# Kernel tuning notes

Measured on AMD Instinct MI355X. Metric: run time of the kernel, lower is better.

Reference implementation:

```python
import jax, jax.numpy as jnp
from jax import lax
import numpy as np

D_MODEL = 1024
BATCH = 16
SEQ = 256
DEPTH = 2
DEC_BATCH = 2
DEC_SEQ = 2048
PAST_LEN = 256

GRID_W = 64
EPS = 1e-6
N_AB = (DEPTH + 1) // 2
N_C = DEPTH // 2
MLA_HEADS = 8
Q_RANK = 256
KV_RANK = 256
NOPE_DIM = 64
ROPE_DIM = 32
V_DIM = 64
ROPE_THETA = 10000.0
Q_BLOCK = 128
SSD_HEADS = 8
SSD_GROUPS = 2
SSD_HPG = SSD_HEADS // SSD_GROUPS
SSD_HEAD_DIM = 64
SSD_STATE = 128
D_SSD = SSD_HEADS * SSD_HEAD_DIM
CONV_W = 5
CONV_CH = D_SSD + 2 * SSD_GROUPS * SSD_STATE
CHUNK = 128
IN_SPLITS = (Q_RANK, KV_RANK, ROPE_DIM, D_SSD, CONV_CH, SSD_HEADS, SSD_HEADS)
IN_AB = sum(IN_SPLITS)
OUT_AB = MLA_HEADS * V_DIM + D_SSD
POOL_WINDOWS = (2, 4, 8, 16)
POOL_GC = D_MODEL // len(POOL_WINDOWS)
D_FF = ((8 * D_MODEL + 3 * 256 - 1) // (3 * 256)) * 256


def rmsnorm(x, g):
    xf = x.astype(jnp.float32)
    y = xf * lax.rsqrt(jnp.mean(xf * xf, axis=-1, keepdims=True) + EPS)
    return (y * g.astype(jnp.float32)).astype(x.dtype)


def split_last(x, sizes):
    idx = np.cumsum(np.array(sizes))[:-1].tolist()
    return jnp.split(x, idx, axis=-1)


def modulation(cvec, w_mod, b_mod):
    m = jnp.expand_dims(jax.nn.silu(cvec) @ w_mod + b_mod, -2)
    return split_last(m, (D_MODEL,) * 6)


def modulate(x, g, shift, scale):
    return rmsnorm(x, g) * (1 + scale) + shift


def axial_rope_tables(n_tokens):
    rows = n_tokens // GRID_W
    row = jnp.repeat(jnp.arange(rows, dtype=jnp.float32), GRID_W)
    col = jnp.tile(jnp.arange(GRID_W, dtype=jnp.float32), rows)
    half = ROPE_DIM // 2
    inv_freq = jnp.power(ROPE_THETA, -jnp.arange(0, half, 2, dtype=jnp.float32) / half)
    ang = jnp.concatenate([row[:, None] * inv_freq, col[:, None] * inv_freq], axis=-1)
    return jnp.cos(ang), jnp.sin(ang)


def apply_rope(x, cos, sin):
    xf = x.astype(jnp.float32)
    x1, x2 = xf[..., : ROPE_DIM // 2], xf[..., ROPE_DIM // 2:]
    return jnp.concatenate([x1 * cos - x2 * sin, x1 * sin + x2 * cos], axis=-1).astype(x.dtype)


def ab_project(h, w_in, q_norm, w_uq, kv_norm):
    b, L, _ = h.shape
    cq, ckv, k_pe, z, xbc, dt_f, dt_b = split_last(h @ w_in, IN_SPLITS)
    q = (rmsnorm(cq, q_norm) @ w_uq).reshape(b, L, MLA_HEADS, NOPE_DIM + ROPE_DIM)
    return q[..., :NOPE_DIM], q[..., NOPE_DIM:], rmsnorm(ckv, kv_norm), k_pe, z, xbc, dt_f, dt_b


def mla_expand_kv(ckv_n, w_ukv):
    b, L, _ = ckv_n.shape
    kv = (ckv_n @ w_ukv).reshape(b, L, MLA_HEADS, NOPE_DIM + V_DIM)
    return kv[..., :NOPE_DIM], kv[..., NOPE_DIM:]


def mla_attend(q_nope, q_pe, k_nope, k_pe, v):
    b, lq, h, _ = q_nope.shape
    nb = lq // Q_BLOCK
    scale = (NOPE_DIM + ROPE_DIM) ** -0.5

    def block(qs):
        qn, qp = qs
        s = jnp.einsum('bqhd,bkhd->bhqk', qn, k_nope) + jnp.einsum('bqhr,bkr->bhqk', qp, k_pe)
        p = jax.nn.softmax(s.astype(jnp.float32) * scale, axis=-1)
        return jnp.einsum('bhqk,bkhd->bqhd', p.astype(v.dtype), v)

    qn_b = q_nope.reshape(b, nb, Q_BLOCK, h, NOPE_DIM).transpose(1, 0, 2, 3, 4)
    qp_b = q_pe.reshape(b, nb, Q_BLOCK, h, ROPE_DIM).transpose(1, 0, 2, 3, 4)
    out = lax.map(block, (qn_b, qp_b))
    return out.transpose(1, 0, 2, 3, 4).reshape(b, lq, h * V_DIM)


def dwconv_centred(x, w, bias):
    y = lax.conv_general_dilated(x, w[:, None, :], window_strides=(1,),
                                 padding=[(CONV_W // 2, CONV_W // 2)],
                                 dimension_numbers=('NWC', 'WIO', 'NWC'),
                                 feature_group_count=x.shape[-1])
    return y + bias


def ssd_chunked(x, dt, A, Bm, Cm, h0):
    b, L, g, hg, p = x.shape
    n = Bm.shape[-1]
    nc = L // CHUNK
    f32 = jnp.float32
    dtf = dt.astype(f32)
    xdt = (x.astype(f32) * dtf[..., None]).reshape(b, nc, CHUNK, g, hg, p)
    a = (dtf * A.astype(f32)).reshape(b, nc, CHUNK, g, hg)
    Bc = Bm.astype(f32).reshape(b, nc, CHUNK, g, n)
    Cc = Cm.astype(f32).reshape(b, nc, CHUNK, g, n)
    acum = jnp.cumsum(a, axis=2)
    seg = acum[:, :, :, None] - acum[:, :, None, :]
    lower = jnp.tril(jnp.ones((CHUNK, CHUNK), dtype=bool))[:, :, None, None]
    decay = jnp.where(lower, jnp.exp(jnp.where(lower, seg, 0.0)), 0.0)
    cb = jnp.einsum('bcign,bcjgn->bcijg', Cc, Bc)
    y_diag = jnp.einsum('bcijg,bcijgh,bcjghp->bcighp', cb, decay, xdt)
    decay_end = jnp.exp(acum[:, :, -1:] - acum)
    chunk_states = jnp.einsum('bcjgn,bcjgh,bcjghp->bcghpn', Bc, decay_end, xdt)
    chunk_decay = jnp.exp(acum[:, :, -1])

    def step(h, inp):
        s, d = inp
        return d[..., None, None] * h + s, h

    h_final, h_prev = lax.scan(step, h0.astype(f32),
                               (jnp.moveaxis(chunk_states, 1, 0), jnp.moveaxis(chunk_decay, 1, 0)))
    h_prev = jnp.moveaxis(h_prev, 0, 1)
    y_off = jnp.einsum('bcign,bcghpn,bcigh->bcighp', Cc, h_prev, jnp.exp(acum))
    y = (y_diag + y_off).reshape(b, L, g, hg, p)
    return y.astype(x.dtype), h_final.astype(x.dtype)


def ssd_mixer(z, xbc, dt_f, dt_b, conv_w, conv_b, dt_bias_f, dt_bias_b, a_log_f, a_log_b,
              d_skip, norm_g, h0_f, h0_b):
    b, L, _ = z.shape
    xbc = jax.nn.silu(dwconv_centred(xbc, conv_w, conv_b))
    xs, Bm, Cm = split_last(xbc, (D_SSD, SSD_GROUPS * SSD_STATE, SSD_GROUPS * SSD_STATE))
    xs = xs.reshape(b, L, SSD_GROUPS, SSD_HPG, SSD_HEAD_DIM)
    Bm = Bm.reshape(b, L, SSD_GROUPS, SSD_STATE)
    Cm = Cm.reshape(b, L, SSD_GROUPS, SSD_STATE)

    def run_dir(dt_raw, dt_bias, a_log, h0, reverse):
        dt = jax.nn.softplus((dt_raw + dt_bias).astype(jnp.float32)).reshape(b, L, SSD_GROUPS, SSD_HPG)
        A = -jnp.exp(a_log.astype(jnp.float32)).reshape(SSD_GROUPS, SSD_HPG)
        xd, dd, Bd, Cd = xs, dt, Bm, Cm
        if reverse:
            xd, dd, Bd, Cd = jnp.flip(xd, 1), jnp.flip(dd, 1), jnp.flip(Bd, 1), jnp.flip(Cd, 1)
        y, hN = ssd_chunked(xd, dd, A, Bd, Cd,
                            h0.reshape(b, SSD_GROUPS, SSD_HPG, SSD_HEAD_DIM, SSD_STATE))
        if reverse:
            y = jnp.flip(y, 1)
        return y, hN.reshape(b, SSD_HEADS, SSD_HEAD_DIM, SSD_STATE)

    y_f, h_f = run_dir(dt_f, dt_bias_f, a_log_f, h0_f, False)
    y_b, h_b = run_dir(dt_b, dt_bias_b, a_log_b, h0_b, True)
    y = y_f + y_b + d_skip.reshape(SSD_GROUPS, SSD_HPG)[..., None] * xs
    y = y.reshape(b, L, D_SSD) * jax.nn.silu(z)
    y = rmsnorm(y.reshape(b, L, SSD_GROUPS, D_SSD // SSD_GROUPS),
                norm_g.reshape(SSD_GROUPS, D_SSD // SSD_GROUPS)).reshape(b, L, D_SSD)
    return y, h_f, h_b


def pool_mixer(h, w_pool, pool_scale):
    b, L, d = h.shape
    hf = h.astype(jnp.float32)
    cs = jnp.concatenate([jnp.zeros((b, 1, d), jnp.float32), jnp.cumsum(hf, axis=1)], axis=1)
    t = np.arange(L)
    outs = []
    for gi, w in enumerate(POOL_WINDOWS):
        lo = np.clip(t - w // 2, 0, L)
        hi = np.clip(t + w // 2, 0, L)
        cnt = jnp.asarray((hi - lo).astype(np.float32))[None, :, None]
        csg = cs[..., gi * POOL_GC:(gi + 1) * POOL_GC]
        mean = (jnp.take(csg, jnp.asarray(hi), axis=1) - jnp.take(csg, jnp.asarray(lo), axis=1)) / cnt
        outs.append(mean - hf[..., gi * POOL_GC:(gi + 1) * POOL_GC])
    pooled = jnp.stack(outs, axis=2).astype(h.dtype)
    out = jnp.einsum('blgc,gcd->blgd', pooled, w_pool).reshape(b, L, d)
    return out * pool_scale


def swiglu(h, w_gate, w_up, w_down):
    return (jax.nn.silu(h @ w_gate) * (h @ w_up)) @ w_down


def setup_inputs(seed: int = 0) -> dict:
    key = jax.random.key(seed)
    ks = jax.random.split(key, 40)
    nrm = jax.random.normal
    D = D_MODEL
    dt0 = jnp.exp(jax.random.uniform(ks[14], (N_AB, SSD_HEADS), minval=np.log(1e-3), maxval=np.log(1e-1)))
    dt1 = jnp.exp(jax.random.uniform(ks[15], (N_AB, SSD_HEADS), minval=np.log(1e-3), maxval=np.log(1e-1)))
    return {
        "x_prompt": nrm(ks[0], (BATCH, SEQ, D), jnp.float32),
        "x_sample": nrm(ks[1], (DEC_BATCH, DEC_SEQ, D), jnp.float32),
        "c": nrm(ks[2], (DEC_BATCH, D), jnp.float32),
        "cache_mla_ckv": nrm(ks[3], (DEC_BATCH, N_AB, PAST_LEN, KV_RANK), jnp.float32),
        "cache_mla_krope": nrm(ks[4], (DEC_BATCH, N_AB, PAST_LEN, ROPE_DIM), jnp.float32),
        "state_ssd_fwd": 0.1 * nrm(ks[5], (DEC_BATCH, N_AB, SSD_HEADS, SSD_HEAD_DIM, SSD_STATE), jnp.float32),
        "state_ssd_bwd": 0.1 * nrm(ks[6], (DEC_BATCH, N_AB, SSD_HEADS, SSD_HEAD_DIM, SSD_STATE), jnp.float32),
        "c_ctx": nrm(ks[7], (D,), jnp.float32),
        "w_mod": 0.5 * D ** -0.5 * nrm(ks[8], (DEPTH, D, 6 * D), jnp.float32),
        "b_mod": 0.01 * nrm(ks[9], (DEPTH, 6 * D), jnp.float32),
        "norm_pre_mix": 1.0 + 0.05 * nrm(ks[10], (DEPTH, D), jnp.float32),
        "norm_post_mix": 1.0 + 0.05 * nrm(ks[11], (DEPTH, D), jnp.float32),
        "norm_pre_ffn": 1.0 + 0.05 * nrm(ks[12], (DEPTH, D), jnp.float32),
        "norm_post_ffn": 1.0 + 0.05 * nrm(ks[13], (DEPTH, D), jnp.float32),
        "w_in_ab": D ** -0.5 * nrm(ks[16], (N_AB, D, IN_AB), jnp.float32),
        "q_norm": 1.0 + 0.05 * nrm(ks[17], (N_AB, Q_RANK), jnp.float32),
# ... rest of the reference not shown
```

## Files before the change

kernel.hip:

```cpp
#include <hip/hip_runtime.h>
#include <hip/hip_cooperative_groups.h>
#include <stdint.h>
#include <stdio.h>
namespace cg = cooperative_groups;

#ifndef SINGLE_LAUNCH
#define SINGLE_LAUNCH 1
#endif

typedef __attribute__((ext_vector_type(8))) short bf16x8;
typedef __attribute__((ext_vector_type(4))) float f32x4;
typedef unsigned short bf16_t;

#define DEVI __device__ __forceinline__

constexpr size_t OFF_WIN   = 0;
constexpr size_t OFF_WUQ   = OFF_WIN   + (size_t)2176*1024*2;
constexpr size_t OFF_WUKV  = OFF_WUQ   + (size_t)768*256*2;
constexpr size_t OFF_WOUT  = OFF_WUKV  + (size_t)1024*256*2;
constexpr size_t OFF_WPOOL = OFF_WOUT  + (size_t)1024*1024*2;
constexpr size_t OFF_WGU   = OFF_WPOOL + (size_t)4*256*256*2;
constexpr size_t OFF_WDN   = OFF_WGU   + (size_t)2*5632*1024*2;
constexpr size_t OFF_MOD   = OFF_WDN   + (size_t)2*1024*2816*2;
constexpr size_t OFF_R1    = OFF_MOD   + (size_t)2*3*6144*4;
// ... 310 lines not shown
          __builtin_amdgcn_s_setprio(1); \
          _Pragma("unroll") for (int i = 0; i < 4; ++i) \
            _Pragma("unroll") for (int j = 0; j < 4; ++j) acc[h * 4 + i][j] = mfma16(af[i], bfr[j], acc[h * 4 + i][j]); \
          __builtin_amdgcn_s_setprio(0); \
          __builtin_amdgcn_sched_barrier(0); \
        } \
      } }
  G8_LOAD(gA, gB)
  G8_WRITE(0)
  G8_LOAD1(gA + 128, gB + 128)
  __syncthreads();
  const int nk = K >> 6;
  for (;;) {
    f32x4 acc[8][4];
#pragma unroll
    for (int i = 0; i < 8; ++i)
#pragma unroll
      for (int j = 0; j < 4; ++j) acc[i][j] = (f32x4){0.f, 0.f, 0.f, 0.f};
    const int tn = t + gridDim.x;
    const bool have_next = tn < T;
    const char *nA = gA, *nB = gB;
    int nm0 = 0, nn0 = 0, nctx = 0;
    if (have_next) {
      const TileInfo tj = tf(tn);
      nA = (const char*)tj.a;
      nB = (const char*)tj.b;
      nm0 = tj.m0; nn0 = tj.n0; nctx = tj.ctx;
    }
#pragma unroll 1
    for (int kt = 0; kt < nk; kt += 2) {
      {
        const bool wrap = (kt + 2 >= nk);
        const char* pa = wrap ? nA : gA + ((kt + 2) << 7);
        const char* pb = wrap ? nB : gB + ((kt + 2) << 7);
        G8_LOAD(pa, pb)
        G8_COMPUTE(0)
        G8_WRITE1(1)
        __syncthreads();
      }
      {
        const bool wrap = (kt + 3 >= nk);
        const char* pa = wrap ? nA + 128 : gA + ((kt + 3) << 7);
        const char* pb = wrap ? nB + 128 : gB + ((kt + 3) << 7);
        G8_LOAD1(pa, pb)
        G8_COMPUTE(1)
        G8_WRITE(0)
        __syncthreads();
      }
    }
#pragma unroll
    for (int i = 0; i < 8; ++i)
#pragma unroll
      for (int j = 0; j < 4; j += 2)
        epi(ctx, m0 + wr * 128 + i * 16 + lg * 4, n0 + wc * 64 + j * 16 + lr, acc[i][j], acc[i][j + 1]);
    if (!have_next) break;
    t = tn; gA = nA; gB = nB; m0 = nm0; n0 = nn0; ctx = nctx;
  }
}

DEVI void tile_mn(int t, int nM, int nN, int& m, int& n) {
  int id = swz_tile(t, nM * nN);
  int per = 8 * nN;
  int gq = id / per, rem = id - gq * per;
  int gsz = min(8, nM - gq * 8);
  m = gq * 8 + rem % gsz;
  n = rem / gsz;
}

NOINL void gemv_tile(const P& p, int t) {
  char* smem = g_smem + VB * 73728;
  const int tid = opaque_tid();
  float* sv = (float*)smem;
  float* red = sv + 3072;
  const int l = t / 192, n0 = (t % 192) * 32;
  for (int i = tid; i < 3072; i += 256) {
    int v = i >> 10, k = i & 1023;
    float cv = (v == 0) ? p.c_ctx[k] : p.c[(v - 1) * 1024 + k];
    sv[i] = cv / (1.f + expf(-cv));
  }
  __syncthreads();
  const int cgp = tid & 7, ks = tid >> 3;
  const float* w = p.w_mod + (size_t)l * 1024 * 6144 + n0 + cgp * 4;
  float a0[4] = {0, 0, 0, 0}, a1[4] = {0, 0, 0, 0}, a2[4] = {0, 0, 0, 0};
#pragma unroll 16
  for (int kk = 0; kk < 32; ++kk) {
    const int k = ks * 32 + kk;
    const float4 wv = *(const float4*)(w + (size_t)k * 6144);
    const float s0 = sv[k], s1 = sv[1024 + k], s2 = sv[2048 + k];
    a0[0] += s0 * wv.x; a0[1] += s0 * wv.y; a0[2] += s0 * wv.z; a0[3] += s0 * wv.w;
    a1[0] += s1 * wv.x; a1[1] += s1 * wv.y; a1[2] += s1 * wv.z; a1[3] += s1 * wv.w;
    a2[0] += s2 * wv.x; a2[1] += s2 * wv.y; a2[2] += s2 * wv.z; a2[3] += s2 * wv.w;
  }
#pragma unroll
  for (int j = 0; j < 4; ++j) {
    red[(ks * 3 + 0) * 32 + cgp * 4 + j] = a0[j];
    red[(ks * 3 + 1) * 32 + cgp * 4 + j] = a1[j];
    red[(ks * 3 + 2) * 32 + cgp * 4 + j] = a2[j];
  }
  __syncthreads();
  if (tid < 96) {
    const int v = tid >> 5, col = tid & 31;
    float s = 0.f;
    for (int q = 0; q < 32; ++q) s += red[(q * 3 + v) * 32 + col];
    s += p.b_mod[l * 6144 + n0 + col];
    WSF(OFF_MOD)[(l * 3 + v) * 6144 + n0 + col] = s;
  }
  __syncthreads();
}

NOINL void transpose_tile(const P& p, int t) {
  char* smem = g_smem + VB * 73728;
  const int tid = opaque_tid();
  const float* src; bf16_t* dst; int K, N, ntn, mode = 0;
  if (t < 544) { src = p.w_in; dst = WSB(OFF_WIN); K = 1024; N = 2096; ntn = 34; }
  else if ((t -= 544) < 48) { src = p.w_uq; dst = WSB(OFF_WUQ); K = 256; N = 768; ntn = 12; }
  else if ((t -= 48) < 64) { src = p.w_ukv; dst = WSB(OFF_WUKV); K = 256; N = 1024; ntn = 16; }
  else if ((t -= 64) < 256) { src = p.w_out; dst = WSB(OFF_WOUT); K = 1024; N = 1024; ntn = 16; }
  else if ((t -= 256) < 64) { int g = t >> 4; t &= 15; src = p.pool_w + (size_t)g * 65536; dst = WSB(OFF_WPOOL) + (size_t)g * 65536; K = 256; N = 256; ntn = 4; }
  else if ((t -= 64) < 1408) { int l = t / 704; t -= l * 704; src = p.w_gate + (size_t)l * 1024 * 2816; dst = WSB(OFF_WGU) + (size_t)l * 5632 * 1024; K = 1024; N = 2816; ntn = 44; mode = 1; }
  else if ((t -= 1408) < 1408) { int l = t / 704; t -= l * 704; src = p.w_up + (size_t)l * 1024 * 2816; dst = WSB(OFF_WGU) + (size_t)l * 5632 * 1024; K = 1024; N = 2816; ntn = 44; mode = 2; }
  else { t -= 1408; int l = t / 704; t -= l * 704; src = p.w_down + (size_t)l * 2816 * 1024; dst = WSB(OFF_WDN) + (size_t)l * 1024 * 2816; K = 2816; N = 1024; ntn = 16; }
  const int kt = t / ntn, nt_ = t - kt * ntn;
  const int k0 = kt * 64, n0 = nt_ * 64;
  float* tile = (float*)smem;
  {
    const int nn = tid & 63, kk0 = tid >> 6;
    const int n = n0 + nn;
    const int nc = n < N ? n : N - 1;
    float v[16];
#pragma unroll
    for (int i = 0; i < 16; ++i) v[i] = src[(size_t)(k0 + kk0 + 4 * i) * N + nc];
#pragma unroll
    for (int i = 0; i < 16; ++i) tile[(kk0 + 4 * i) * 65 + nn] = (n < N) ? v[i] : 0.f;
  }
  __syncthreads();
#pragma unroll
  for (int i = 0; i < 2; ++i) {
    const int id = tid + 256 * i;
    const int nn = id >> 3, kc = id & 7;
    const int n = n0 + nn;
    uint4 pk;
    pk.x = pack2(tile[(kc * 8 + 0) * 65 + nn], tile[(kc * 8 + 1) * 65 + nn]);
    pk.y = pack2(tile[(kc * 8 + 2) * 65 + nn], tile[(kc * 8 + 3) * 65 + nn]);
    pk.z = pack2(tile[(kc * 8 + 4) * 65 + nn], tile[(kc * 8 + 5) * 65 + nn]);
    pk.w = pack2(tile[(kc * 8 + 6) * 65 + nn], tile[(kc * 8 + 7) * 65 + nn]);
    int drow = n;
    if (mode == 1) drow = (n >> 4) * 32 + (n & 15);
    else if (mode == 2) drow = (n >> 4) * 32 + 16 + (n & 15);
    *(uint4*)(dst + (size_t)drow * K + k0 + kc * 8) = pk;
  }
  __syncthreads();
}

template <bool UPD, bool MOD, bool FIRST, bool LASTW, bool TWO>
DEVI void rowop(const P& p, const bf16_t* msrc, const bf16_t* msrc2, const float* wpost, int gate_idx, const float* wpre, int shift_idx,
                int scale_idx, int layer_g, int layer_m) {
  const int lane = threadIdx.x & 63, wave = threadIdx.x >> 6;
  const float* modg = WSF(OFF_MOD) + (size_t)layer_g * 3 * 6144;
  const float* modm = WSF(OFF_MOD) + (size_t)layer_m * 3 * 6144;
  bf16_t* hbuf = WSB(OFF_H);
  for (int r = blockIdx.x * 8 + wave; r < 8192; r += gridDim.x * 8) {
    const int v = r < 4096 ? 0 : 1 + ((r - 4096) >> 11);
    const float* mvg = modg + v * 6144;
    const float* mvm = modm + v * 6144;
    float4 x[4];
    if (FIRST) {
      const float* xin = r < 4096 ? p.x_prompt + (size_t)r * 1024 : p.x_sample + (size_t)(r - 4096) * 1024;
#pragma unroll
      for (int i = 0; i < 4; ++i) x[i] = *(const float4*)(xin + lane * 4 + 256 * i);
    } else {
#pragma unroll
      for (int i = 0; i < 4; ++i) {
        const uint2 xb = *(const uint2*)(WSB(OFF_XR) + (size_t)r * 1024 + lane * 4 + 256 * i);
        x[i].x = __uint_as_float(xb.x << 16); x[i].y = __uint_as_float(xb.x & 0xffff0000u);
        x[i].z = __uint_as_float(xb.y << 16); x[i].w = __uint_as_float(xb.y & 0xffff0000u);
      }
    }
    if (UPD) {
      float4 m[4];
      float ss = 0.f;
#pragma unroll
      for (int i = 0; i < 4; ++i) {
        const uint2 mb = *(const uint2*)(msrc + (size_t)r * 1024 + lane * 4 + 256 * i);
        m[i].x = __uint_as_float(mb.x << 16); m[i].y = __uint_as_float(mb.x & 0xffff0000u);
        m[i].z = __uint_as_float(mb.y << 16); m[i].w = __uint_as_float(mb.y & 0xffff0000u);
        if (TWO) {
          const uint2 mc = *(const uint2*)(msrc2 + (size_t)r * 1024 + lane * 4 + 256 * i);
          m[i].x += __uint_as_float(mc.x << 16); m[i].y += __uint_as_float(mc.x & 0xffff0000u);
          m[i].z += __uint_as_float(mc.y << 16); m[i].w += __uint_as_float(mc.y & 0xffff0000u);
        }
        ss += m[i].x * m[i].x + m[i].y * m[i].y + m[i].z * m[i].z + m[i].w * m[i].w;
      }
      ss = wave_sum(ss);
      const float rs = rsqrtf(ss * (1.f / 1024.f) + 1e-6f);
#pragma unroll
      for (int i = 0; i < 4; ++i) {
        const int col = lane * 4 + 256 * i;
        const float4 wp = *(const float4*)(wpost + col);
        const float4 g = *(const float4*)(mvg + gate_idx * 1024 + col);
        x[i].x += g.x * (m[i].x * rs * wp.x);
        x[i].y += g.y * (m[i].y * rs * wp.y);
        x[i].z += g.z * (m[i].z * rs * wp.z);
        x[i].w += g.w * (m[i].w * rs * wp.w);
        if (LASTW) *(float4*)(p.out + (size_t)r * 1024 + col) = x[i];
        else {
          uint2 xo;
          xo.x = pack2(x[i].x, x[i].y);
          xo.y = pack2(x[i].z, x[i].w);
          *(uint2*)(WSB(OFF_XR) + (size_t)r * 1024 + col) = xo;
        }
      }
    }
    if (MOD) {
      float ss = 0.f;
#pragma unroll
      for (int i = 0; i < 4; ++i) ss += x[i].x * x[i].x + x[i].y * x[i].y + x[i].z * x[i].z + x[i].w * x[i].w;
      ss = wave_sum(ss);
      const float rs = rsqrtf(ss * (1.f / 1024.f) + 1e-6f);
#pragma unroll
      for (int i = 0; i < 4; ++i) {
        const int col = lane * 4 + 256 * i;
        const float4 wp = *(const float4*)(wpre + col);
        const float4 sh = *(const float4*)(mvm + shift_idx * 1024 + col);
        const float4 sc = *(const float4*)(mvm + scale_idx * 1024 + col);
        uint2 o;
        o.x = pack2(x[i].x * rs * wp.x * (1.f + sc.x) + sh.x, x[i].y * rs * wp.y * (1.f + sc.y) + sh.y);
        o.y = pack2(x[i].z * rs * wp.z * (1.f + sc.z) + sh.z, x[i].w * rs * wp.w * (1.f + sc.w) + sh.w);
        *(uint2*)(hbuf + (size_t)r * 1024 + col) = o;
      }
    }
  }
}

NOINL void prep_rows(const P& p) {
  const int lane = threadIdx.x & 63, wave = threadIdx.x >> 6;
  const float* proj = WSF(OFF_R1);
  for (int r = blockIdx.x * 8 + wave; r < 8192; r += gridDim.x * 8) {
    const float* pr = proj + (size_t)r * 2096;
    const int kvrow = r < 4096 ? r : 4096 + ((r - 4096) >> 11) * 2304 + 256 + ((r - 4096) & 2047);
    const float4 ld_cq = *(const float4*)(pr + lane * 4);
    const float4 ld_ckv = *(const float4*)(pr + 256 + lane * 4);
    const float ld_kpe = pr[512 + (lane & 31)];
    const float ld_dt = pr[2080 + (lane & 15)];
    {
      const float4 a = ld_cq;
      float ss = wave_sum(a.x * a.x + a.y * a.y + a.z * a.z + a.w * a.w);
      const float rs = rsqrtf(ss * (1.f / 256.f) + 1e-6f);
      const float4 g = *(const float4*)(p.q_norm + lane * 4);
      uint2 o;
      o.x = pack2(a.x * rs * g.x, a.y * rs * g.y);
      o.y = pack2(a.z * rs * g.z, a.w * rs * g.w);
      *(uint2*)(WSB(OFF_CQN) + (size_t)r * 256 + lane * 4) = o;
    }
    {
      const float4 a = ld_ckv;
      float ss = wave_sum(a.x * a.x + a.y * a.y + a.z * a.z + a.w * a.w);
      const float rs = rsqrtf(ss * (1.f / 256.f) + 1e-6f);
      const float4 g = *(const float4*)(p.kv_norm + lane * 4);
      float4 vv;
      vv.x = a.x * rs * g.x; vv.y = a.y * rs * g.y; vv.z = a.z * rs * g.z; vv.w = a.w * rs * g.w;
      if (r < 4096) *(float4*)(p.out + OUT_CKV + (size_t)r * 256 + lane * 4) = vv;
      uint2 o;
      o.x = pack2(vv.x, vv.y);
      o.y = pack2(vv.z, vv.w);
      *(uint2*)(WSB(OFF_CKV) + (size_t)kvrow * 256 + lane * 4) = o;
    }
    {
      const float kv = (lane < 32) ? ld_kpe : 0.f;
      const float partner = __shfl_xor(kv, 16, 64);
      if (r < 4096) {
        if (lane < 32) {
          p.out[OUT_KR + (size_t)r * 32 + lane] = kv;
          WSB(OFF_KPE)[(size_t)kvrow * 32 + lane] = f2bf(kv);
        }
      } else {
        const int t = (r - 4096) & 2047;
        const int ii = lane & 15;
        const float pos = (ii < 8) ? (float)(t >> 6) : (float)(t & 63);
        const float fr = rope_freq(ii & 7);
        const float ang = pos * fr;
        float cs, sn;
        fast_sincos(ang, sn, cs);
        const float o = (lane < 16) ? (kv * cs - partner * sn) : (partner * sn + kv * cs);
        if (lane < 32) WSB(OFF_KPE)[(size_t)kvrow * 32 + lane] = f2bf(o);
      }
    }
    if (lane < 16) {
      const int dir = lane >> 3, hh = lane & 7;
      const float raw = ld_dt + (dir ? p.dtb_b[hh] : p.dtb_f[hh]);
      const float sp = raw > 20.f ? raw : log1pf(expf(raw));
      WSF(OFF_DTV)[((size_t)dir * 8192 + r) * 8 + hh] = sp;
    }
  }
}

NOINL void prep_cache(const P& p) {
  const int gt = blockIdx.x * 512 + threadIdx.x, gs = gridDim.x * 512;
  for (int i = gt; i < 2 * 256 * 256; i += gs) {
    int b = i >> 16, rem = i & 65535;
    WSB(OFF_CKV)[(size_t)(4096 + b * 2304) * 256 + rem] = f2bf(p.cache_ckv[i]);
  }
  for (int i = gt; i < 2 * 256 * 32; i += gs) {
    int b = i >> 13, rem = i & 8191;
    WSB(OFF_KPE)[(size_t)(4096 + b * 2304) * 32 + rem] = f2bf(p.cache_kr[i]);
  }
}

NOINL void conv_tile(const P& p, int t) {
  char* smem = g_smem + VB * 73728;
  const int tid = opaque_tid();
  float* sin_ = (float*)smem;
  float* sout = sin_ + 68 * 64;
  const int tt_ = t >> 4, ct = t & 15;
  const int r0 = tt_ * 64, c0 = ct * 64;
  int s0, s1;
  if (r0 < 4096) { s0 = r0 & ~255; s1 = s0 + 256; } else { s0 = 4096 + ((r0 - 4096) & ~2047); s1 = s0 + 2048; }
  const float* proj = WSF(OFF_R1);
  {
    const int rr0 = tid >> 6, cc = tid & 63;
    float v[17];
#pragma unroll
    for (int k = 0; k < 17; ++k) {
      const int r = r0 - 2 + rr0 + 4 * k;
      const int rc = r < s0 ? s0 : (r >= s1 ? s1 - 1 : r);
      v[k] = proj[(size_t)rc * 2096 + 1056 + c0 + cc];
    }
#pragma unroll
    for (int k = 0; k < 17; ++k) {
      const int r = r0 - 2 + rr0 + 4 * k;
      sin_[(rr0 + 4 * k) * 64 + cc] = (r >= s0 && r < s1) ? v[k] : 0.f;
    }
  }
  __syncthreads();
  {
    const int cc = tid & 63, tq = tid >> 6;
// ... 663 lines not shown
NOINL void ph_gemm_proj(const P& p) {
  float* proj = WSF(OFF_R1);
  const bf16_t* A = WSB(OFF_H);
  const bf16_t* B = WSB(OFF_WIN);
  auto epi = [&](int ctx, int row, int col, f32x4 v0, f32x4 v1) {
#pragma unroll
    for (int q = 0; q < 4; ++q) {
      if (col < 2096) proj[(size_t)(row + q) * 2096 + col] = v0[q];
      if (col + 16 < 2096) proj[(size_t)(row + q) * 2096 + col + 16] = v1[q];
    }
  };
  gemm8_stream(256, 1024, 1024, 1024,
    [=](int t) {
      TileInfo r;
      int m, n; tile_mn(t, 32, 8, m, n);
      r.m0 = m * 256; r.n0 = n * 256; r.ctx = 0;
      r.a = A + (size_t)r.m0 * 1024; r.b = B + (size_t)r.n0 * 1024;
      return r;
    }, epi);
  gemm_stream(64, 1024, 1024, 1024, g_smem + VB * 73728,
    [=](int t) {
      TileInfo r;
      r.m0 = t * 128; r.n0 = 2048; r.ctx = 0;
      r.a = A + (size_t)r.m0 * 1024; r.b = B + (size_t)2048 * 1024;
      return r;
    }, epi);
}

NOINL void ph_gemm_f32out(const P& p, const bf16_t* A, int lda, const bf16_t* B, int ldb, int K, bf16_t* C, int N) {
  const int nN = N / 128;
  gemm_stream(64 * nN, lda, ldb, K, g_smem + VB * 73728,
    [=](int t) {
      TileInfo r;
      int m, n; tile_mn(t, 64, nN, m, n);
      r.m0 = m * 128; r.n0 = n * 128; r.ctx = 0;
      r.a = A + (size_t)r.m0 * lda; r.b = B + (size_t)r.n0 * ldb;
      return r;
    },
    [&](int ctx, int row, int col, f32x4 v0, f32x4 v1) {
#pragma unroll
      for (int q = 0; q < 4; ++q) {
        C[(size_t)(row + q) * N + col] = f2bf(v0[q]);
        C[(size_t)(row + q) * N + col + 16] = f2bf(v1[q]);
      }
    });
}

NOINL void ph_gemm8_splitk(const P& p, const bf16_t* A, int lda, const bf16_t* B, int ldb, int Khalf, bf16_t* C0, bf16_t* C1) {
  gemm8_stream(256, lda, ldb, Khalf,
    [=](int t) {
      TileInfo r;
      const int id = swz_tile(t, 256);
      const int ks = id >> 7, rem = id & 127;
      r.m0 = (rem >> 2) * 256; r.n0 = (rem & 3) * 256; r.ctx = ks;
      r.a = A + (size_t)r.m0 * lda + (size_t)ks * Khalf; r.b = B + (size_t)r.n0 * ldb + (size_t)ks * Khalf;
      return r;
    },
    [&](int ks, int row, int col, f32x4 v0, f32x4 v1) {
      bf16_t* C = ks ? C1 : C0;
#pragma unroll
      for (int q = 0; q < 4; ++q) {
        C[(size_t)(row + q) * 1024 + col] = f2bf(v0[q]);
        C[(size_t)(row + q) * 1024 + col + 16] = f2bf(v1[q]);
      }
    });
}

NOINL void ph_gemm_qkv(const P& p) {
  bf16_t* qo = WSB(OFF_Q);
  bf16_t* kn = WSB(OFF_KN);
  bf16_t* vt = WSB(OFF_VT);
  const bf16_t* Aq = WSB(OFF_CQN);
  const bf16_t* Bq = WSB(OFF_WUQ);
  const bf16_t* Ak = WSB(OFF_CKV);
  const bf16_t* Bk = WSB(OFF_WUKV);
  gemm_stream(384 + 544, 256, 256, 256, g_smem + VB * 73728,
    [=](int t) {
      TileInfo r;
      int m, n;
      if (t < 384) {
        tile_mn(t, 64, 6, m, n);
        r.m0 = m * 128; r.n0 = n * 128; r.ctx = 0;
        r.a = Aq + (size_t)r.m0 * 256; r.b = Bq + (size_t)r.n0 * 256;
      } else {
        tile_mn(t - 384, 68, 8, m, n);
        r.m0 = m * 128; r.n0 = n * 128; r.ctx = 1;
        r.a = Ak + (size_t)r.m0 * 256; r.b = Bk + (size_t)r.n0 * 256;
      }
      return r;
    },
    [&](int ctx, int row, int col, f32x4 v0, f32x4 v1) {
      if (ctx == 0) {
        const float scl = 0.10206207261596575f * 1.4426950408889634f;
        const int tn = col >> 4;
        const bool rope = ((tn % 6) == 4) && (row >= 4096);
        const int ii = col & 15;
        const float fr = rope_freq(ii & 7);
#pragma unroll
        for (int q = 0; q < 4; ++q) {
          float a = v0[q], b = v1[q];
          if (rope) {
            const int tt = (row + q - 4096) & 2047;
            const float pos = (ii < 8) ? (float)(tt >> 6) : (float)(tt & 63);
            const float ang = pos * fr;
            float cs, sn;
            fast_sincos(ang, sn, cs);
            const float x1 = a, x2 = b;
            a = x1 * cs - x2 * sn;
            b = x1 * sn + x2 * cs;
          }
          qo[(size_t)(row + q) * 768 + col] = f2bf(a * scl);
          qo[(size_t)(row + q) * 768 + col + 16] = f2bf(b * scl);
        }
      } else {
        const int hh = col >> 7, j = col & 127;
        if (j < 64) {
#pragma unroll
          for (int q = 0; q < 4; ++q) {
            kn[(size_t)(row + q) * 512 + hh * 64 + j] = f2bf(v0[q]);
            kn[(size_t)(row + q) * 512 + hh * 64 + j + 16] = f2bf(v1[q]);
          }
        } else {
          uint2 o0, o1;
          o0.x = pack2(v0[0], v0[1]); o0.y = pack2(v0[2], v0[3]);
          o1.x = pack2(v1[0], v1[1]); o1.y = pack2(v1[2], v1[3]);
          *(uint2*)(vt + (size_t)(hh * 64 + j - 64) * 8704 + row) = o0;
          *(uint2*)(vt + (size_t)(hh * 64 + j - 64 + 16) * 8704 + row) = o1;
        }
      }
    });
}

NOINL void ph_gemm_ffn_up(const P& p, int layer) {
  bf16_t* gu = WSB(OFF_R1);
  const bf16_t* A = WSB(OFF_H);
  const bf16_t* B = WSB(OFF_WGU) + (size_t)layer * 5632 * 1024;
  gemm8_stream(32 * 22, 1024, 1024, 1024,
    [=](int t) {
      TileInfo r;
      int m, n; tile_mn(t, 32, 22, m, n);
      r.m0 = m * 256; r.n0 = n * 256; r.ctx = 0;
      r.a = A + (size_t)r.m0 * 1024; r.b = B + (size_t)r.n0 * 1024;
      return r;
    },
    [&](int ctx, int row, int col, f32x4 v0, f32x4 v1) {
      const int oc = (col >> 5) * 16 + (col & 15);
#pragma unroll
      for (int q = 0; q < 4; ++q) gu[(size_t)(row + q) * 2816 + oc] = f2bf(silu(v0[q]) * v1[q]);
    });
}

NOINL void ph_gemm_pool(const P& p) {
  bf16_t* mix = WSB(OFF_R1);
  const bf16_t* A = WSB(OFF_CAT);
  const bf16_t* B = WSB(OFF_WPOOL);
  gemm_stream(512, 1024, 256, 256, g_smem + VB * 73728,
    [=](int t) {
      TileInfo r;
      const int id = swz_tile(t, 512);
      const int g = id >> 7, rem = id & 127;
      r.m0 = (rem >> 1) * 128; r.n0 = (rem & 1) * 128; r.ctx = g;
      r.a = A + (size_t)r.m0 * 1024 + g * 256; r.b = B + (size_t)g * 65536 + (size_t)r.n0 * 256;
      return r;
    },
    [&](int g, int row, int col, f32x4 v0, f32x4 v1) {
      const int c0 = g * 256 + col;
      const float s0 = p.pool_scale[c0], s1 = p.pool_scale[c0 + 16];
#pragma unroll
      for (int q = 0; q < 4; ++q) {
        mix[(size_t)(row + q) * 1024 + c0] = f2bf(v0[q] * s0);
        mix[(size_t)(row + q) * 1024 + c0 + 16] = f2bf(v1[q] * s1);
      }
    });
}


#define XB_TMO      128
#define XB_XCNT(j)  (256  + 64 * (j))
#define XB_XSUB(j)  (1280 + 64 * (j))
#define XB_XGEN(j)  (2304 + 64 * (j))
#define XB_TOP      3328
#define XB_TOPGEN   3392
#define XCD_BAR_WORDS 3456
#define XB_SPIN_CAP (1u << 22)
#define LAS __attribute__((address_space(3)))
DEVI unsigned xb_ld(unsigned* p) { return __hip_atomic_load(p, __ATOMIC_RELAXED, __HIP_MEMORY_SCOPE_AGENT); }
DEVI unsigned xb_add(unsigned* p, unsigned v) { return __hip_atomic_fetch_add(p, v, __ATOMIC_RELAXED, __HIP_MEMORY_SCOPE_AGENT); }
DEVI unsigned xb_xcc_id() { return (unsigned)__builtin_amdgcn_s_getreg((3 << 11) | 20) & 0xFu; }
#define XB_SPIN(cond, bar) do { unsigned _sp = 0; while (cond) { __builtin_amdgcn_s_sleep(1); \
    if ((++_sp & 255u) == 0u) { if (xb_ld(&(bar)[XB_TMO])) break; if (_sp > XB_SPIN_CAP) { atomicAdd(&(bar)[XB_TMO], 1u); break; } } } } while (0)
struct XcdBarrier { unsigned* bar; unsigned x; volatile LAS unsigned* st; };
DEVI XcdBarrier xcd_barrier_post(unsigned* bar, volatile LAS unsigned* st) {
  XcdBarrier b; b.bar = bar; b.x = xb_xcc_id(); b.st = st;
  if (threadIdx.x == 0) (void)xb_add(&bar[XB_XCNT(b.x)], 1u);
  return b;
}
DEVI void xcd_barrier_complete(unsigned* bar, unsigned x, unsigned& nloc, unsigned& nx) {
  const unsigned G = gridDim.x * gridDim.y * gridDim.z;
  unsigned sum, cnt, mine, sp = 0u;
  for (;;) {
    sum = 0u; cnt = 0u; mine = 0u;
#pragma unroll
    for (unsigned j = 0; j < 16; ++j) { const unsigned c = xb_ld(&bar[XB_XCNT(j)]); sum += c; cnt += (c > 0u) ? 1u : 0u; mine = (j == x) ? c : mine; }
    if (sum == G) break;
    __builtin_amdgcn_s_sleep(1);
    if ((++sp & 255u) == 0u) { if (xb_ld(&bar[XB_TMO])) break; if (sp > XB_SPIN_CAP) { atomicAdd(&bar[XB_TMO], 1u); break; } }
  }
  nloc = mine > 0u ? mine : 1u; nx = cnt > 0u ? cnt : 1u;
}
DEVI void xcd_barrier(const XcdBarrier& b) {
  asm volatile("s_waitcnt vmcnt(0)" ::: "memory");
  __syncthreads();
  if (threadIdx.x == 0) {
    unsigned* bar = b.bar;
    __builtin_amdgcn_s_waitcnt(0);
    unsigned nloc = b.st[0], nx = b.st[1];
    if (nloc == 0u) { xcd_barrier_complete(bar, b.x, nloc, nx); b.st[0] = nloc; b.st[1] = nx; }
    const unsigned old = xb_add(&bar[XB_XSUB(b.x)], 1u);
    const unsigned gen = old / nloc;
    if (old + 1u == (gen + 1u) * nloc) {
      __builtin_amdgcn_fence(__ATOMIC_RELEASE, "agent");
      asm volatile("s_waitcnt vmcnt(0)" ::: "memory");
      const unsigned og = xb_add(&bar[XB_TOP], 1u);
      const unsigned tg = og / nx;
      if (og + 1u == (tg + 1u) * nx) xb_add(&bar[XB_TOPGEN], 1u);
      else XB_SPIN(xb_ld(&bar[XB_TOPGEN]) == tg, bar);
      __builtin_amdgcn_fence(__ATOMIC_ACQUIRE, "agent");
      xb_add(&bar[XB_XGEN(b.x)], 1u);
      asm volatile("s_waitcnt vmcnt(0)" ::: "memory");
    } else {
      XB_SPIN(xb_ld(&bar[XB_XGEN(b.x)]) == gen, bar);
      __builtin_amdgcn_fence(__ATOMIC_ACQUIRE, "agent");
      asm volatile("s_waitcnt vmcnt(0)" ::: "memory");
    }
  }
  __syncthreads();
}

constexpr int NPHASE = 18;
#ifndef REPMASK
#define REPMASK 0
#endif
#ifndef ATPROBE
#define ATPROBE 0
#endif
#ifndef P6PROBE
#define P6PROBE 1
#endif
#ifndef PHMASK
#define PHMASK 0x3ffff
#endif
#define PH(n) if constexpr ((PHMASK >> (n)) & 1)

__global__ void __launch_bounds__(512, 2) mega(P p, int lo, int hi) {
  __shared__ uint4 xb_words;
  if (threadIdx.x == 0) xb_words = make_uint4(0u, 0u, 0u, 0u);
  __syncthreads();
  XcdBarrier xb = xcd_barrier_post((unsigned*)(p.ws + OFF_BAR), (volatile LAS unsigned*)&xb_words);
  if (lo < 0) cg::this_grid().sync();
  PH(0) if (lo <= 0 && 0 < hi) {
#if (REPMASK >> 0) & 1
    int nrep = 2; asm volatile("" : "+s"(nrep));
    for (int rep = 0; rep < nrep; ++rep) {
      if (rep) xcd_barrier(xb);
#else
    {
#endif
        for (int t0_ = blockIdx.x * 2; t0_ < 384 + 5200; t0_ += gridDim.x * 2) {
          const int t = min(t0_ + VB, 384 + 5200 - 1);
          if (t < 384) gemv_tile(p, t); else transpose_tile(p, t - 384);
        }
    }
  }
  if (lo <= 0 && 0 + 1 < hi) xcd_barrier(xb);
  PH(1) if (lo <= 1 && 1 < hi) {
#if (REPMASK >> 1) & 1
    int nrep = 2; asm volatile("" : "+s"(nrep));
    for (int rep = 0; rep < nrep; ++rep) {
      if (rep) xcd_barrier(xb);
#else
    {
#endif
        rowop<false, true, true, false, false>(p, nullptr, nullptr, nullptr, 0, p.n_pre_mix, 0, 1, 0, 0);
    }
  }
  if (lo <= 1 && 1 + 1 < hi) xcd_barrier(xb);
  PH(2) if (lo <= 2 && 2 < hi) {
#if (REPMASK >> 2) & 1
    int nrep = 2; asm volatile("" : "+s"(nrep));
    for (int rep = 0; rep < nrep; ++rep) {
      if (rep) xcd_barrier(xb);
#else
    {
#endif
        ph_gemm_proj(p);
    }
  }
  if (lo <= 2 && 2 + 1 < hi) xcd_barrier(xb);
  PH(3) if (lo <= 3 && 3 < hi) {
#if (REPMASK >> 3) & 1
    int nrep = 2; asm volatile("" : "+s"(nrep));
    for (int rep = 0; rep < nrep; ++rep) {
      if (rep) xcd_barrier(xb);
#else
    {
#endif
        prep_rows(p);
        prep_cache(p);
        for (int t0_ = VT_FIRST; t0_ < 2048; t0_ += gridDim.x * 2) conv_tile(p, min(t0_ + VT_OFF, 2047));
    }
  }
  if (lo <= 3 && 3 + 1 < hi) xcd_barrier(xb);
  PH(4) if (lo <= 4 && 4 < hi) {
#if (REPMASK >> 4) & 1
    int nrep = 2; asm volatile("" : "+s"(nrep));
    for (int rep = 0; rep < nrep; ++rep) {
      if (rep) xcd_barrier(xb);
#else
    {
#endif
        ph_gemm_qkv(p);
        for (int t0_ = VT_FIRST; t0_ < 512; t0_ += gridDim.x * 2) chunk_state_item(p, min(t0_ + VT_OFF, 511));
    }
  }
  if (lo <= 4 && 4 + 1 < hi) xcd_barrier(xb);
  PH(5) if (lo <= 5 && 5 < hi) {
#if (REPMASK >> 5) & 1
    int nrep = 2; asm volatile("" : "+s"(nrep));
    for (int rep = 0; rep < nrep; ++rep) {
      if (rep) xcd_barrier(xb);
#else
    {
#endif
        scan_states(p);
    }
  }
  if (lo <= 5 && 5 + 1 < hi) xcd_barrier(xb);
  PH(6) if (lo <= 6 && 6 < hi) {
#if (REPMASK >> 6) & 1
    int nrep = 2; asm volatile("" : "+s"(nrep));
    for (int rep = 0; rep < nrep; ++rep) {
      if (rep) xcd_barrier(xb);
#else
    {
#endif
        for (int t = blockIdx.x; t < 512; t += gridDim.x) attn8_item(p, t);
        for (int t0_ = VT_FIRST; t0_ < 512; t0_ += gridDim.x * 2) ssd_y_item(p, min(t0_ + VT_OFF, 511));
    }
  }
  if (lo <= 6 && 6 + 1 < hi) xcd_barrier(xb);
  PH(7) if (lo <= 7 && 7 < hi) {
#if (REPMASK >> 7) & 1
    int nrep = 2; asm volatile("" : "+s"(nrep));
    for (int rep = 0; rep < nrep; ++rep) {
      if (rep) xcd_barrier(xb);
#else
    {
#endif
        ph_gemm8_splitk(p, WSB(OFF_CAT), 1024, WSB(OFF_WOUT), 1024, 512, WSB(OFF_R1), WSB(OFF_R1) + (size_t)8192 * 1024);
    }
  }
  if (lo <= 7 && 7 + 1 < hi) xcd_barrier(xb);
  PH(8) if (lo <= 8 && 8 < hi) {
#if (REPMASK >> 8) & 1
    int nrep = 2; asm volatile("" : "+s"(nrep));
    for (int rep = 0; rep < nrep; ++rep) {
      if (rep) xcd_barrier(xb);
#else
    {
#endif
        rowop<true, true, true, false, true>(p, WSB(OFF_R1), WSB(OFF_R1) + (size_t)8192 * 1024, p.n_post_mix, 2, p.n_pre_ffn, 3, 4, 0, 0);
    }
  }
  if (lo <= 8 && 8 + 1 < hi) xcd_barrier(xb);
  PH(9) if (lo <= 9 && 9 < hi) {
#if (REPMASK >> 9) & 1
    int nrep = 2; asm volatile("" : "+s"(nrep));
    for (int rep = 0; rep < nrep; ++rep) {
      if (rep) xcd_barrier(xb);
#else
    {
#endif
        ph_gemm_ffn_up(p, 0);
    }
  }
  if (lo <= 9 && 9 + 1 < hi) xcd_barrier(xb);
  PH(10) if (lo <= 10 && 10 < hi) {
#if (REPMASK >> 10) & 1
    int nrep = 2; asm volatile("" : "+s"(nrep));
    for (int rep = 0; rep < nrep; ++rep) {
      if (rep) xcd_barrier(xb);
#else
    {
#endif
        ph_gemm8_splitk(p, WSB(OFF_R1), 2816, WSB(OFF_WDN), 2816, 1408, WSB(OFF_R2), WSB(OFF_R2) + (size_t)8192 * 1024);
    }
  }
  if (lo <= 10 && 10 + 1 < hi) xcd_barrier(xb);
  PH(11) if (lo <= 11 && 11 < hi) {
#if (REPMASK >> 11) & 1
    int nrep = 2; asm volatile("" : "+s"(nrep));
    for (int rep = 0; rep < nrep; ++rep) {
      if (rep) xcd_barrier(xb);
#else
    {
#endif
        rowop<true, true, false, false, true>(p, WSB(OFF_R2), WSB(OFF_R2) + (size_t)8192 * 1024, p.n_post_ffn, 5, p.n_pre_mix + 1024, 0, 1, 0, 1);
    }
  }
  if (lo <= 11 && 11 + 1 < hi) xcd_barrier(xb);
  PH(12) if (lo <= 12 && 12 < hi) {
#if (REPMASK >> 12) & 1
    int nrep = 2; asm volatile("" : "+s"(nrep));
    for (int rep = 0; rep < nrep; ++rep) {
      if (rep) xcd_barrier(xb);
#else
    {
#endif
        pool_phase(p);
    }
  }
  if (lo <= 12 && 12 + 1 < hi) xcd_barrier(xb);
  PH(13) if (lo <= 13 && 13 < hi) {
#if (REPMASK >> 13) & 1
    int nrep = 2; asm volatile("" : "+s"(nrep));
    for (int rep = 0; rep < nrep; ++rep) {
      if (rep) xcd_barrier(xb);
#else
    {
#endif
        ph_gemm_pool(p);
    }
  }
  if (lo <= 13 && 13 + 1 < hi) xcd_barrier(xb);
  PH(14) if (lo <= 14 && 14 < hi) {
#if (REPMASK >> 14) & 1
    int nrep = 2; asm volatile("" : "+s"(nrep));
    for (int rep = 0; rep < nrep; ++rep) {
      if (rep) xcd_barrier(xb);
#else
    {
#endif
        rowop<true, true, false, false, false>(p, WSB(OFF_R1), nullptr, p.n_post_mix + 1024, 2, p.n_pre_ffn + 1024, 3, 4, 1, 1);
    }
  }
  if (lo <= 14 && 14 + 1 < hi) xcd_barrier(xb);
  PH(15) if (lo <= 15 && 15 < hi) {
#if (REPMASK >> 15) & 1
    int nrep = 2; asm volatile("" : "+s"(nrep));
    for (int rep = 0; rep < nrep; ++rep) {
      if (rep) xcd_barrier(xb);
#else
    {
#endif
        ph_gemm_ffn_up(p, 1);
    }
  }
  if (lo <= 15 && 15 + 1 < hi) xcd_barrier(xb);
  PH(16) if (lo <= 16 && 16 < hi) {
#if (REPMASK >> 16) & 1
    int nrep = 2; asm volatile("" : "+s"(nrep));
    for (int rep = 0; rep < nrep; ++rep) {
      if (rep) xcd_barrier(xb);
#else
    {
#endif
        ph_gemm8_splitk(p, WSB(OFF_R1), 2816, WSB(OFF_WDN) + (size_t)1024 * 2816, 2816, 1408, WSB(OFF_R2), WSB(OFF_R2) + (size_t)8192 * 1024);
    }
  }
  if (lo <= 16 && 16 + 1 < hi) xcd_barrier(xb);
  PH(17) if (lo <= 17 && 17 < hi) {
#if (REPMASK >> 17) & 1
    int nrep = 2; asm volatile("" : "+s"(nrep));
    for (int rep = 0; rep < nrep; ++rep) {
      if (rep) xcd_barrier(xb);
#else
    {
#endif
        rowop<true, false, false, true, true>(p, WSB(OFF_R2), WSB(OFF_R2) + (size_t)8192 * 1024, p.n_post_ffn + 1024, 5, nullptr, 0, 0, 1, 1);
    }
  }
}

extern "C" void kernel_launch(void* const* d_in, const int* in_sizes, int n_in, void* d_out, int out_size, void* d_ws,
                              size_t ws_size, hipStream_t stream) {
  P p{};
  const float** f = (const float**)&p;
  for (int i = 0; i < 33; ++i) f[i] = (const float*)d_in[i];
  p.out = (float*)d_out;
  p.ws = (char*)d_ws;
  static int grid_blocks = 0;
  if (!grid_blocks) {
    int dev = 0, cus = 0, per_cu = 0;
    hipGetDevice(&dev);
    hipDeviceGetAttribute(&cus, hipDeviceAttributeMultiprocessorCount, dev);
    hipOccupancyMaxActiveBlocksPerMultiprocessor(&per_cu, mega, 512, 0);
    if (per_cu > 1) per_cu = 1;
    if (per_cu < 1) per_cu = 1;
    grid_blocks = cus * per_cu;
  }
  hipMemsetAsync((char*)d_ws + OFF_BAR, 0, XCD_BAR_WORDS * 4, stream);
#if SINGLE_LAUNCH
  int lo = 0, hi = NPHASE;
  void* args[] = {&p, &lo, &hi};
  hipError_t e = hipLaunchCooperativeKernel((void*)mega, dim3(grid_blocks), dim3(512), args, 0, stream);
  if (e != hipSuccess) fprintf(stderr, "cooperative launch failed: %s (grid %d)\n", hipGetErrorString(e), grid_blocks);
#else
  for (int ph = 0; ph < NPHASE; ++ph) mega<<<grid_blocks, 512, 0, stream>>>(p, ph, ph + 1);
#endif
}
```

Before: 871.8 us.

## Reorder pool mixer: project first, then apply windowed pooling inside row op

Removes the separate pooling phase and its grid barrier. The per-group pool projection GEMM now reads the normalised hidden rows directly. The windowed average-minus-center pooling is applied to the projected output inside the post-mix row operation, which relies on pooling and the linear projection commuting. This saves one phase and one intermediate buffer pass, but each row op now reads up to 16 neighbour rows per column group. Correctness depends on pool_scale and the projection commuting with the pooling, and on the window semantics matching the original.

```diff
diff --git a/kernel.hip b/kernel.hip
--- a/kernel.hip
+++ b/kernel.hip
@@ -486,7 +486,7 @@
   __syncthreads();
 }
 
-template <bool UPD, bool MOD, bool FIRST, bool LASTW, bool TWO>
+template <bool UPD, bool MOD, bool FIRST, bool LASTW, bool TWO, bool POOL = false>
 DEVI void rowop(const P& p, const bf16_t* msrc, const bf16_t* msrc2, const float* wpost, int gate_idx, const float* wpre, int shift_idx,
                 int scale_idx, int layer_g, int layer_m) {
   const int lane = threadIdx.x & 63, wave = threadIdx.x >> 6;
@@ -513,8 +513,33 @@
     if (UPD) {
       float4 m[4];
       float ss = 0.f;
+      int ps0 = 0, pL = 0;
+      if (POOL) { if (r < 4096) { ps0 = r & ~255; pL = 256; } else { ps0 = 4096 + ((r - 4096) & ~2047); pL = 2048; } }
 #pragma unroll
       for (int i = 0; i < 4; ++i) {
+        if (POOL) {
+          constexpr int dummy = 0; (void)dummy;
+          const int W2 = 1 << i;
+          const int t = r - ps0;
+          const int lo = max(t - W2, 0), hi = min(t + W2, pL);
+          float a0 = 0.f, a1 = 0.f, a2 = 0.f, a3 = 0.f;
+          uint2 ctr = make_uint2(0u, 0u);
+#pragma unroll
+          for (int k = 0; k < 2 * W2; ++k) {
+            const int u = t - W2 + k;
+            const int uc = min(max(u, 0), pL - 1);
+            const uint2 g = *(const uint2*)(msrc + (size_t)(ps0 + uc) * 1024 + lane * 4 + 256 * i);
+            const float w = (u >= 0 && u < pL) ? 1.f : 0.f;
+            a0 += w * __uint_as_float(g.x << 16); a1 += w * __uint_as_float(g.x & 0xffff0000u);
+            a2 += w * __uint_as_float(g.y << 16); a3 += w * __uint_as_float(g.y & 0xffff0000u);
+            if (k == W2) ctr = g;
+          }
+          const float inv = 1.f / (float)(hi - lo);
+          m[i].x = a0 * inv - __uint_as_float(ctr.x << 16); m[i].y = a1 * inv - __uint_as_float(ctr.x & 0xffff0000u);
+          m[i].z = a2 * inv - __uint_as_float(ctr.y << 16); m[i].w = a3 * inv - __uint_as_float(ctr.y & 0xffff0000u);
+          ss += m[i].x * m[i].x + m[i].y * m[i].y + m[i].z * m[i].z + m[i].w * m[i].w;
+          continue;
+        }
         const uint2 mb = *(const uint2*)(msrc + (size_t)r * 1024 + lane * 4 + 256 * i);
         m[i].x = __uint_as_float(mb.x << 16); m[i].y = __uint_as_float(mb.x & 0xffff0000u);
         m[i].z = __uint_as_float(mb.y << 16); m[i].w = __uint_as_float(mb.y & 0xffff0000u);
@@ -1484,7 +1509,7 @@
 
 NOINL void ph_gemm_pool(const P& p) {
   bf16_t* mix = WSB(OFF_R1);
-  const bf16_t* A = WSB(OFF_CAT);
+  const bf16_t* A = WSB(OFF_H);
   const bf16_t* B = WSB(OFF_WPOOL);
   gemm_stream(512, 1024, 256, 256, g_smem + VB * 73728,
     [=](int t) {
@@ -1749,10 +1774,8 @@
 #else
     {
 #endif
-        pool_phase(p);
-    }
-  }
-  if (lo <= 12 && 12 + 1 < hi) xcd_barrier(xb);
+    }
+  }
   PH(13) if (lo <= 13 && 13 < hi) {
 #if (REPMASK >> 13) & 1
     int nrep = 2; asm volatile("" : "+s"(nrep));
@@ -1773,7 +1796,7 @@
 #else
     {
 #endif
-        rowop<true, true, false, false, false>(p, WSB(OFF_R1), nullptr, p.n_post_mix + 1024, 2, p.n_pre_ffn + 1024, 3, 4, 1, 1);
+        rowop<true, true, false, false, false, true>(p, WSB(OFF_R1), nullptr, p.n_post_mix + 1024, 2, p.n_pre_ffn + 1024, 3, 4, 1, 1);
     }
   }
   if (lo <= 14 && 14 + 1 < hi) xcd_barrier(xb);
```

New measurement: 861.8 us. No clear change (-1.1%).
